# Kernel tuning notes

Measured on AMD Instinct MI355X. Metric: run time of the kernel, lower is better.

Reference implementation:

```python
"""Two-layer hybrid decoder trunk (parallel gated token mixers + ConvFFN + per-layer embeddings).

Inputs:
  x : (BATCH, SEQ, D_MODEL) residual-stream input
  p : (DEPTH, BATCH, SEQ, PLE_DIM) per-layer input embeddings
  parameters stacked over DEPTH (see setup_inputs)
Output:
  (BATCH, SEQ, D_MODEL) after the final RMSNorm.

Per layer:
  h = RMSNorm(x)
  [z_pool | z_u | z_v | z_gate_a | z_gate_b] = h @ W_in          (one combined input projection)
  A: causal multi-scale pooling (windows 2,4,8,16 over 4 channel groups, mean minus self,
     per-group linear map, per-channel scale) -> W_branch_a -> D_MODEL
  B: chunked causal spatial gating unit (chunks of 128, per-head masked lower-triangular
     128x128 position-mixing matrix + per-position bias, u * (W_s norm(v) + b)) -> W_branch_b
  x = x + (sigmoid(z_gate_a) * y_a + sigmoid(z_gate_b) * y_b) @ W_out
  x = x + ConvFFN(RMSNorm(x))   (up-proj, causal depthwise conv width 3, GELU-gated, down-proj)
  x = x + sigmoid(RMSNorm(x) @ W_ple_gate) * (p[i] @ W_ple)
"""
import jax, jax.numpy as jnp
from jax import lax


D_MODEL = 1024
BATCH = 2
SEQ = 8192
DEPTH = 2

POOL_WINDOWS = (2, 4, 8, 16)
POOL_GROUPS = len(POOL_WINDOWS)
POOL_WIDTH = D_MODEL
POOL_GROUP = POOL_WIDTH // POOL_GROUPS
SGU_CHUNK = 128
SGU_WIDTH = D_MODEL
SGU_HEADS = 8
SGU_HEAD_DIM = SGU_WIDTH // SGU_HEADS
N_BRANCHES = 2
IN_WIDTH = POOL_WIDTH + 2 * SGU_WIDTH + N_BRANCHES * D_MODEL
D_FF = 2816
CONV_WIDTH = 3
PLE_DIM = 256
EPS = 1e-6


def rmsnorm(x, g):
    xf = x.astype(jnp.float32)
    y = xf * lax.rsqrt(jnp.mean(xf * xf, axis=-1, keepdims=True) + EPS)
    return (y * g.astype(jnp.float32)).astype(x.dtype)


def pool_mixer(h, w_pool, pool_scale):
    T = h.shape[1]
    hf = h.astype(jnp.float32)
    c = jnp.cumsum(hf, axis=1)
    t = jnp.arange(T)
    outs = []
    for gi, w in enumerate(POOL_WINDOWS):
        sl = slice(gi * POOL_GROUP, (gi + 1) * POOL_GROUP)
        cg = c[..., sl]
        prev = jnp.pad(cg, ((0, 0), (w, 0), (0, 0)))[:, :T]
        cnt = jnp.minimum(t + 1, w).astype(jnp.float32)[None, :, None]
        outs.append((cg - prev) / cnt - hf[..., sl])
    pooled = jnp.stack(outs, axis=2).astype(h.dtype)
    y = jnp.einsum('btgc,gcd->btgd', pooled, w_pool)
    return y.reshape(h.shape) * pool_scale


def spatial_gating(z_uv, sgu_norm, w_spatial, b_spatial):
    B, T, _ = z_uv.shape
    z = jax.nn.gelu(z_uv, approximate=False)
    u, v = z[..., :SGU_WIDTH], z[..., SGU_WIDTH:]
    v = rmsnorm(v, sgu_norm)
    nc = T // SGU_CHUNK
    v = v.reshape(B, nc, SGU_CHUNK, SGU_HEADS, SGU_HEAD_DIM)
    mask = jnp.tril(jnp.ones((SGU_CHUNK, SGU_CHUNK), dtype=w_spatial.dtype))
    ws = w_spatial * mask[None]
    mixed = jnp.einsum('hts,bnshd->bnthd', ws, v)
    mixed = mixed + jnp.transpose(b_spatial)[None, None, :, :, None]
    return u * mixed.reshape(B, T, SGU_WIDTH)


def conv_ffn(h, w_up, conv_w, conv_b, w_down):
    T = h.shape[1]
    up = h @ w_up
    up_pad = jnp.pad(up, ((0, 0), (CONV_WIDTH - 1, 0), (0, 0)))
    conv = conv_b
    for k in range(CONV_WIDTH):
        conv = conv + conv_w[k] * up_pad[:, k:k + T]
    a, b = conv[..., :D_FF], conv[..., D_FF:]
    return (jax.nn.gelu(a, approximate=False) * b) @ w_down


def setup_inputs(seed: int = 0) -> dict:
    key = jax.random.key(seed)
    ks = jax.random.split(key, 24)
    f32 = jnp.float32
    L, D = DEPTH, D_MODEL

    def nrm(k, shape, scale):
        return jax.random.normal(k, shape, f32) * scale

    def gain(k, shape):
        return 1.0 + 0.05 * jax.random.normal(k, shape, f32)

    return {
        "x": nrm(ks[0], (BATCH, SEQ, D), 1.0),
        "p": nrm(ks[1], (DEPTH, BATCH, SEQ, PLE_DIM), 1.0),
        "mix_norm": gain(ks[2], (L, D)),
        "w_in": nrm(ks[3], (L, D, IN_WIDTH), D ** -0.5),
        "w_pool": nrm(ks[4], (L, POOL_GROUPS, POOL_GROUP, POOL_GROUP), POOL_GROUP ** -0.5),
        "pool_scale": gain(ks[5], (L, POOL_WIDTH)),
        "sgu_norm": gain(ks[6], (L, SGU_WIDTH)),
        "w_spatial": nrm(ks[7], (L, SGU_HEADS, SGU_CHUNK, SGU_CHUNK), 0.5 * SGU_CHUNK ** -0.5),
        "b_spatial": gain(ks[8], (L, SGU_HEADS, SGU_CHUNK)),
        "w_branch_a": nrm(ks[9], (L, POOL_WIDTH, D), POOL_WIDTH ** -0.5),
        "w_branch_b": nrm(ks[10], (L, SGU_WIDTH, D), SGU_WIDTH ** -0.5),
        "w_out": nrm(ks[11], (L, D, D), D ** -0.5),
        "ffn_norm": gain(ks[12], (L, D)),
        "w_up": nrm(ks[13], (L, D, 2 * D_FF), D ** -0.5),
        "conv_w": nrm(ks[14], (L, CONV_WIDTH, 2 * D_FF), CONV_WIDTH ** -0.5),
        "conv_b": nrm(ks[15], (L, 2 * D_FF), 0.02),
        "w_down": nrm(ks[16], (L, D_FF, D), D_FF ** -0.5),
        "ple_norm": gain(ks[17], (L, D)),
        "w_ple_gate": nrm(ks[18], (L, D, D), D ** -0.5),
        "w_ple": nrm(ks[19], (L, PLE_DIM, D), PLE_DIM ** -0.5),
        "final_norm": gain(ks[20], (D,)),
    }


def reference(x, p, mix_norm, w_in, w_pool, pool_scale, sgu_norm, w_spatial, b_spatial,
              w_branch_a, w_branch_b, w_out, ffn_norm, w_up, conv_w, conv_b, w_down,
              ple_norm, w_ple_gate, w_ple, final_norm):
    o_uv = POOL_WIDTH
    o_gate = POOL_WIDTH + 2 * SGU_WIDTH
    for i in range(DEPTH):
        h = rmsnorm(x, mix_norm[i])
        z = h @ w_in[i]
        z_pool = z[..., :o_uv]
        z_uv = z[..., o_uv:o_gate]
        z_gate = z[..., o_gate:]
        y_a = pool_mixer(z_pool, w_pool[i], pool_scale[i]) @ w_branch_a[i]
        y_b = spatial_gating(z_uv, sgu_norm[i], w_spatial[i], b_spatial[i]) @ w_branch_b[i]
        gates = jax.nn.sigmoid(z_gate.astype(jnp.float32)).astype(x.dtype)
        g_a, g_b = gates[..., :D_MODEL], gates[..., D_MODEL:]
        x = x + (g_a * y_a + g_b * y_b) @ w_out[i]
        h = rmsnorm(x, ffn_norm[i])
        x = x + conv_ffn(h, w_up[i], conv_w[i], conv_b[i], w_down[i])
        gate = jax.nn.sigmoid((rmsnorm(x, ple_norm[i]) @ w_ple_gate[i]).astype(jnp.float32)).astype(x.dtype)
        x = x + gate * (p[i] @ w_ple[i])
    return rmsnorm(x, final_norm)
```

## Files before the change

### kernel.hip

```cpp
#include <hip/hip_runtime.h>
#include <hip/hip_cooperative_groups.h>
#include <cstdio>
#include <cstdint>
namespace cg = cooperative_groups;

#define LAS __attribute__((address_space(3)))
typedef unsigned short bf16_t;
typedef short bf16x8 __attribute__((ext_vector_type(8)));
typedef float f32x4 __attribute__((ext_vector_type(4)));
typedef float f32x2 __attribute__((ext_vector_type(2)));
typedef unsigned u32x4 __attribute__((ext_vector_type(4)));
typedef unsigned u32x2 __attribute__((ext_vector_type(2)));

constexpr int M = 16384, SEQ = 8192, D = 1024, NIN = 5120, FF = 2816, NUP = 5632, PLE = 256;
constexpr float EPS = 1e-6f;
constexpr size_t MiB = 1u << 20;
constexpr size_t WS_SSQA = 0, WS_SSQB = 1 * MiB, WS_SSQV = 2 * MiB;
constexpr size_t WS_CTL = 3 * MiB, CTL_BYTES = 16384;
constexpr size_t WS_W = 4 * MiB;
constexpr size_t W_IN = WS_W, W_POOL = W_IN + (size_t)NIN * D * 2, W_A = W_POOL + (size_t)D * 256 * 2, W_B = W_A + (size_t)D * D * 2, W_O = W_B + (size_t)D * D * 2,
                 W_UP = W_O + (size_t)D * D * 2, W_DN = W_UP + (size_t)NUP * D * 2, W_PG = W_DN + (size_t)D * FF * 2, W_PLE = W_PG + (size_t)D * D * 2, W_S16 = W_PLE + (size_t)D * PLE * 2,
                 W_END = W_S16 + (size_t)8 * 128 * 128 * 2;
constexpr size_t WS_XB = 40 * MiB, WS_BIG = 72 * MiB, WS_END = 256 * MiB;
static_assert(W_END <= WS_XB, "weights fit");
// ... 98 lines not shown
        const int atype = u.pn >> 2;
        if (atype == 2) epi_act_store<1>(acc, rs, E.Z, NIN, row0, col0, E.ssqv + (size_t)((u.pn - 8) * 4 + wc) * M, true, fq);
        else epi_act_store<0>(acc, rs, E.Z, NIN, row0, col0, nullptr, false, fq);
    } else if (mode == MODE_POOL) {
        f32x4 sc[2][2];
#pragma unroll
        for (int bj = 0; bj < 2; ++bj) { sc[bj][0] = *(const f32x4*)(E.pool_scale + col0 + bj * 128); sc[bj][1] = *(const f32x4*)(E.pool_scale + col0 + bj * 128 + 4); }
#pragma unroll
        for (int ai = 0; ai < 2; ++ai)
#pragma unroll
            for (int m = 0; m < 4; ++m)
#pragma unroll
                for (int bj = 0; bj < 2; ++bj) *(u32x4*)(E.Z + (size_t)(row0 + ai * 128 + m * 16) * NIN + col0 + bj * 128) = pack8(acc[ai][bj][m][0] * sc[bj][0], acc[ai][bj][m][1] * sc[bj][1]);
    } else if (mode == MODE_YA) {
        u32x4 g[2][4][2];
#pragma unroll
        for (int ai = 0; ai < 2; ++ai)
#pragma unroll
            for (int m = 0; m < 4; ++m)
#pragma unroll
                for (int bj = 0; bj < 2; ++bj) g[ai][m][bj] = *(const u32x4*)(E.Z + (size_t)(row0 + ai * 128 + m * 16) * NIN + 3072 + col0 + bj * 128);
#pragma unroll
        for (int ai = 0; ai < 2; ++ai)
#pragma unroll
            for (int m = 0; m < 4; ++m)
#pragma unroll
                for (int bj = 0; bj < 2; ++bj) { const f32x4 v0 = acc[ai][bj][m][0], v1 = acc[ai][bj][m][1]; const u32x4 gg = g[ai][m][bj]; u32x4 w;
                    w.x = cvt_pk_bf16(v0[0] * sigm(bf_lo(gg.x)), v0[1] * sigm(bf_hi(gg.x))); w.y = cvt_pk_bf16(v0[2] * sigm(bf_lo(gg.y)), v0[3] * sigm(bf_hi(gg.y)));
                    w.z = cvt_pk_bf16(v1[0] * sigm(bf_lo(gg.z)), v1[1] * sigm(bf_hi(gg.z))); w.w = cvt_pk_bf16(v1[2] * sigm(bf_lo(gg.w)), v1[3] * sigm(bf_hi(gg.w)));
                    *(u32x4*)(E.Z + (size_t)(row0 + ai * 128 + m * 16) * NIN + 3072 + col0 + bj * 128) = w; }
    } else if (mode == MODE_YB) {
#pragma unroll
        for (int ai = 0; ai < 2; ++ai) { u32x4 g[4][2], c[4][2];
#pragma unroll
            for (int m = 0; m < 4; ++m)
#pragma unroll
                for (int bj = 0; bj < 2; ++bj) { const bf16_t* gp = E.Z + (size_t)(row0 + ai * 128 + m * 16) * NIN + 4096 + col0 + bj * 128; g[m][bj] = *(const u32x4*)gp; c[m][bj] = *(const u32x4*)(gp - 1024); }
#pragma unroll
            for (int m = 0; m < 4; ++m)
#pragma unroll
                for (int bj = 0; bj < 2; ++bj) { const f32x4 v0 = acc[ai][bj][m][0], v1 = acc[ai][bj][m][1]; const u32x4 gg = g[m][bj], cc = c[m][bj]; u32x4 w;
                    w.x = cvt_pk_bf16(bf_lo(cc.x) + v0[0] * sigm(bf_lo(gg.x)), bf_hi(cc.x) + v0[1] * sigm(bf_hi(gg.x))); w.y = cvt_pk_bf16(bf_lo(cc.y) + v0[2] * sigm(bf_lo(gg.y)), bf_hi(cc.y) + v0[3] * sigm(bf_hi(gg.y)));
                    w.z = cvt_pk_bf16(bf_lo(cc.z) + v1[0] * sigm(bf_lo(gg.z)), bf_hi(cc.z) + v1[1] * sigm(bf_hi(gg.z))); w.w = cvt_pk_bf16(bf_lo(cc.w) + v1[2] * sigm(bf_lo(gg.w)), bf_hi(cc.w) + v1[3] * sigm(bf_hi(gg.w)));
                    *(u32x4*)(E.Z + (size_t)(row0 + ai * 128 + m * 16) * NIN + 4096 + col0 + bj * 128) = w; }
            EPI_FENCE; }
    } else if (mode == MODE_E) {
#pragma unroll
        for (int ai = 0; ai < 2; ++ai)
#pragma unroll
            for (int m = 0; m < 4; ++m)
#pragma unroll
                for (int bj = 0; bj < 2; ++bj) *(u32x4*)(E.C16 + (size_t)(row0 + ai * 128 + m * 16) * D + col0 + bj * 128) = pack8(acc[ai][bj][m][0], acc[ai][bj][m][1]);
    } else if (mode == MODE_RES) {
        float* sslot = E.ssq_out + (size_t)(u.pn * 4 + wc) * M;
        u32x4 x[2][4][2];
#pragma unroll
        for (int ai = 0; ai < 2; ++ai)
#pragma unroll
            for (int m = 0; m < 4; ++m)
#pragma unroll
                for (int bj = 0; bj < 2; ++bj) x[ai][m][bj] = *(const u32x4*)(E.xin16 + (size_t)(row0 + ai * 128 + m * 16) * D + col0 + bj * 128);
#pragma unroll
        for (int ai = 0; ai < 2; ++ai) {
#pragma unroll
            for (int m = 0; m < 4; ++m) { const int row = row0 + ai * 128 + m * 16; float sq = 0.f;
#pragma unroll
                for (int bj = 0; bj < 2; ++bj) { const u32x4 xx = x[ai][m][bj];
                    const f32x4 x0 = (f32x4){bf_lo(xx.x), bf_hi(xx.x), bf_lo(xx.y), bf_hi(xx.y)} + acc[ai][bj][m][0], x1 = (f32x4){bf_lo(xx.z), bf_hi(xx.z), bf_lo(xx.w), bf_hi(xx.w)} + acc[ai][bj][m][1];
                    sq += sumsq8(x0, x1); *(u32x4*)(E.xout16 + (size_t)row * D + col0 + bj * 128) = pack8(x0, x1); }
                sq += __shfl_xor(sq, 16); sq += __shfl_xor(sq, 32); if (fq == 0) sslot[row] = sq; }
            EPI_FENCE; }
    } else {
        float rs[2][4]; epi_rstd(E.ssq_in, row0, fq, rs);
        float* sslot = E.ssq_out + (size_t)(u.pn * 4 + wc) * M;
#pragma unroll
        for (int ai = 0; ai < 2; ++ai)
#pragma unroll
            for (int mh = 0; mh < 2; ++mh) { u32x4 x[2][2], c[2][2];
#pragma unroll
                for (int mm = 0; mm < 2; ++mm)
#pragma unroll
                    for (int bj = 0; bj < 2; ++bj) { const size_t off = (size_t)(row0 + ai * 128 + (2 * mh + mm) * 16) * D + col0 + bj * 128; x[mm][bj] = *(const u32x4*)(E.xin16 + off); c[mm][bj] = *(const u32x4*)(E.C16 + off); }
#pragma unroll
                for (int mm = 0; mm < 2; ++mm) { const int m = 2 * mh + mm, row = row0 + ai * 128 + m * 16; float sq = 0.f;
#pragma unroll
                    for (int bj = 0; bj < 2; ++bj) { const u32x4 xx = x[mm][bj], cc = c[mm][bj];
                        const f32x4 c0 = (f32x4){bf_lo(cc.x), bf_hi(cc.x), bf_lo(cc.y), bf_hi(cc.y)}, c1 = (f32x4){bf_lo(cc.z), bf_hi(cc.z), bf_lo(cc.w), bf_hi(cc.w)};
                        f32x4 v0 = acc[ai][bj][m][0] * rs[ai][m], v1 = acc[ai][bj][m][1] * rs[ai][m];
#pragma unroll
                        for (int e = 0; e < 4; ++e) { v0[e] = sigm(v0[e]) * c0[e]; v1[e] = sigm(v1[e]) * c1[e]; }
                        const f32x4 x0 = (f32x4){bf_lo(xx.x), bf_hi(xx.x), bf_lo(xx.y), bf_hi(xx.y)} + v0, x1 = (f32x4){bf_lo(xx.z), bf_hi(xx.z), bf_lo(xx.w), bf_hi(xx.w)} + v1;
                        sq += sumsq8(x0, x1); *(u32x4*)(E.xout16 + (size_t)row * D + col0 + bj * 128) = pack8(x0, x1); }
                    sq += __shfl_xor(sq, 16); sq += __shfl_xor(sq, 32); if (fq == 0) sslot[row] = sq; }
                }
    }
}

__device__ __forceinline__ void gemm_phase(LAS unsigned char* lds, const Sched& S, const Epi& E) {
    int tid_ = threadIdx.x; asm volatile("" : "+v"(tid_));
    const int tid = tid_, wid = __builtin_amdgcn_readfirstlane(tid >> 6), lane = tid & 63, wr = wid >> 2, wc = wid & 3, fr = lane & 15, fq = lane >> 4;
    int R0, C0, R1, C1; stage_rc(tid * 16, R0, C0); stage_rc(tid * 16 + 8192, R1, C1);
    const int Rb0 = (R0 & ~31) + perm32(R0 & 31), Rb1 = (R1 & ~31) + perm32(R1 & 31);
    const size_t kstep = (size_t)(BK * 2);
    const unsigned ldsw = (unsigned)wid * 1024u;
    const int aoff = lds_byte(wr * 64 + fr, fq * 8), boff = lds_byte(wc * 32 + fr, fq * 8);
#define PG8_SA(b, h) (((b) * 2 + (h)) * HTB)
#define PG8_SB(b, h) ((4 + (b) * 2 + (h)) * HTB)
#define PG8_STAGE(bufoff, gbase, v0, v1) do { \
        __builtin_amdgcn_global_load_lds((const unsigned*)((const char*)(gbase) + (v0)), (LAS unsigned*)(lds + (bufoff) + ldsw), 16, 0, 0); \
        __builtin_amdgcn_global_load_lds((const unsigned*)((const char*)(gbase) + (v1)), (LAS unsigned*)(lds + (bufoff) + ldsw + 8192), 16, 0, 0); } while (0)
#define PG8_LDA(dst, b, h) do { _Pragma("unroll") for (int m = 0; m < 4; ++m) _Pragma("unroll") for (int k = 0; k < 2; ++k) dst[m][k] = *(const LAS bf16x8*)(lds + PG8_SA(b, h) + aoff + m * 2048 + k * 1024); } while (0)
#define PG8_LDB(dst, b, h) do { _Pragma("unroll") for (int n = 0; n < 2; ++n) _Pragma("unroll") for (int k = 0; k < 2; ++k) dst[n][k] = *(const LAS bf16x8*)(lds + PG8_SB(b, h) + boff + n * 2048 + k * 1024); } while (0)
#define PG8_MMA(ai, bj, At, Bt) do { __builtin_amdgcn_s_setprio(1); _Pragma("unroll") for (int m = 0; m < 4; ++m) _Pragma("unroll") for (int n = 0; n < 2; ++n) _Pragma("unroll") for (int k = 0; k < 2; ++k) \
        acc[ai][bj][m][n] = __builtin_amdgcn_mfma_f32_16x16x32_bf16(Bt[n][k], At[m][k], acc[ai][bj][m][n], 0, 0, 0); __builtin_amdgcn_s_setprio(0); } while (0)
#define PG8_WAIT_V(n) asm volatile("s_waitcnt vmcnt(" #n ")" ::: "memory")
#define PG8_WAIT_L(n) asm volatile("s_waitcnt lgkmcnt(" #n ")" ::: "memory")
#define PG8_BAR __builtin_amdgcn_s_barrier()
#define PG8_SCHED __builtin_amdgcn_sched_barrier(0)
    Unit cur, nxt; int ui = 0;
    if (!S.next(0, cur)) return;
    f32x4 acc[2][2][4][2];
#pragma unroll
    for (int a = 0; a < 2; ++a)
#pragma unroll
        for (int b = 0; b < 2; ++b)
#pragma unroll
            for (int m = 0; m < 4; ++m)
#pragma unroll
                for (int n = 0; n < 2; ++n) acc[a][b][m][n] = (f32x4){0.f, 0.f, 0.f, 0.f};
    bf16x8 At[4][2], B0[2][2], B1[2][2];
    const char* cA = cur.a; const char* cB = cur.b;
    const unsigned RA0 = R0 * 2, RA1 = R1 * 2, RB0 = Rb0 * 2, RB1 = Rb1 * 2, CC0 = C0 * 2, CC1 = C1 * 2;
#define PG8_STA(bufoff, gbase, ld) PG8_STAGE(bufoff, gbase, RA0 * (unsigned)(ld) + CC0, RA1 * (unsigned)(ld) + CC1)
#define PG8_STB(bufoff, gbase, ld) PG8_STAGE(bufoff, gbase, RB0 * (unsigned)(ld) + CC0, RB1 * (unsigned)(ld) + CC1)
    int lda = cur.lda, ldb = cur.ldb;
    { const size_t hA = (size_t)HALF * lda * 2, hB = (size_t)HALF * ldb * 2;
    PG8_STB(PG8_SB(0, 0), cB, ldb); PG8_STB(PG8_SB(0, 1), cB + hB, ldb); PG8_STA(PG8_SA(0, 0), cA, lda); PG8_STA(PG8_SA(0, 1), cA + hA, lda);
    if (wr == 1) PG8_BAR;
    PG8_WAIT_V(2); PG8_BAR;
    PG8_STB(PG8_SB(1, 0), cB + kstep, ldb); PG8_STA(PG8_SA(1, 0), cA + kstep, lda); PG8_STB(PG8_SB(1, 1), cB + hB + kstep, ldb);
    PG8_WAIT_V(6); PG8_BAR; }
    for (;;) {
        const bool has_next = S.next(ui + 1, nxt);
        const char* nA = has_next ? nxt.a : cA; const char* nB = has_next ? nxt.b : cB;
        const int nlda = has_next ? nxt.lda : lda, nldb = has_next ? nxt.ldb : ldb;
        const size_t hA = (size_t)HALF * lda * 2;
        const int nt = cur.nt;
        const int nt_main = has_next ? nt : nt - 2;
        for (int t = 0; t < nt_main; t += 2) {
            const bool last = (t == nt - 2);
            const char* a1 = cA + (size_t)(t + 1) * kstep;
            const char* a2 = last ? nA : cA + (size_t)(t + 2) * kstep; const char* b2 = last ? nB : cB + (size_t)(t + 2) * kstep;
            const char* a3 = a2 + kstep; const char* b3 = b2 + kstep;
            const int xlda = last ? nlda : lda, xldb = last ? nldb : ldb;
            const size_t xhA = (size_t)HALF * xlda * 2, xhB = (size_t)HALF * xldb * 2;
            PG8_LDB(B0, 0, 0); PG8_LDB(B1, 0, 1); PG8_SCHED; PG8_LDA(At, 0, 0); PG8_STA(PG8_SA(1, 1), a1 + hA, lda);
            PG8_WAIT_V(8); PG8_WAIT_L(0); PG8_BAR; PG8_MMA(0, 0, At, B0); PG8_MMA(0, 1, At, B1); PG8_BAR; PG8_SCHED;
            PG8_LDA(At, 0, 1); PG8_STB(PG8_SB(0, 0), b2, xldb); PG8_STB(PG8_SB(0, 1), b2 + xhB, xldb); PG8_STA(PG8_SA(0, 0), a2, xlda);
            PG8_WAIT_V(8); PG8_WAIT_L(0); PG8_BAR; PG8_MMA(1, 0, At, B0); PG8_MMA(1, 1, At, B1); PG8_BAR; PG8_SCHED;
            PG8_LDB(B0, 1, 0); PG8_LDB(B1, 1, 1); PG8_SCHED; PG8_LDA(At, 1, 0); PG8_STA(PG8_SA(0, 1), a2 + xhA, xlda);
            PG8_WAIT_V(8); PG8_WAIT_L(0); PG8_BAR; PG8_MMA(0, 0, At, B0); PG8_MMA(0, 1, At, B1); PG8_BAR; PG8_SCHED;
            PG8_LDA(At, 1, 1); PG8_STB(PG8_SB(1, 0), b3, xldb); PG8_STB(PG8_SB(1, 1), b3 + xhB, xldb); PG8_STA(PG8_SA(1, 0), a3, xlda);
            PG8_WAIT_V(8); PG8_WAIT_L(0); PG8_BAR; PG8_MMA(1, 0, At, B0); PG8_MMA(1, 1, At, B1); PG8_BAR; PG8_SCHED;
        }
        if (!has_next) {
            const char* a1 = cA + (size_t)(nt - 1) * kstep;
            PG8_LDB(B0, 0, 0); PG8_LDB(B1, 0, 1); PG8_SCHED; PG8_LDA(At, 0, 0); PG8_STA(PG8_SA(1, 1), a1 + hA, lda);
            PG8_WAIT_V(8); PG8_WAIT_L(0); PG8_BAR; PG8_MMA(0, 0, At, B0); PG8_MMA(0, 1, At, B1); PG8_BAR; PG8_SCHED;
            PG8_LDA(At, 0, 1);
            PG8_WAIT_V(2); PG8_WAIT_L(0); PG8_BAR; PG8_MMA(1, 0, At, B0); PG8_MMA(1, 1, At, B1); PG8_BAR; PG8_SCHED;
            PG8_LDB(B0, 1, 0); PG8_LDB(B1, 1, 1); PG8_SCHED; PG8_LDA(At, 1, 0);
            PG8_WAIT_V(0); PG8_WAIT_L(0); PG8_BAR; PG8_MMA(0, 0, At, B0); PG8_MMA(0, 1, At, B1); PG8_BAR; PG8_SCHED;
            PG8_LDA(At, 1, 1);
            PG8_WAIT_L(0); PG8_BAR; PG8_MMA(1, 0, At, B0); PG8_MMA(1, 1, At, B1); PG8_BAR; PG8_SCHED;
        }
        if (wr == 0) PG8_BAR;
        epi_run(E, acc, cur, wr, wc, fr, fq);
        if (!has_next) break;
#pragma unroll
        for (int a = 0; a < 2; ++a)
#pragma unroll
            for (int b = 0; b < 2; ++b)
#pragma unroll
                for (int m = 0; m < 4; ++m)
#pragma unroll
                    for (int n = 0; n < 2; ++n) acc[a][b][m][n] = (f32x4){0.f, 0.f, 0.f, 0.f};
        cur = nxt; cA = nA; cB = nB; lda = nlda; ldb = nldb; ++ui;
        if (wr == 1) PG8_BAR;
    }
#undef PG8_STA
#undef PG8_STB
    PG8_WAIT_V(0);
    PG8_BAR;
#undef PG8_SA
#undef PG8_SB
#undef PG8_STAGE
#undef PG8_LDA
#undef PG8_LDB
#undef PG8_MMA
#undef PG8_WAIT_V
#undef PG8_WAIT_L
#undef PG8_BAR
#undef PG8_SCHED
}

struct Params { const float* in[21]; float* out; unsigned char* ws; int ph_lo, ph_hi; };
typedef const __attribute__((address_space(4))) Params* KP;
__device__ __forceinline__ KP kparams() { KP k = (KP)__builtin_amdgcn_kernarg_segment_ptr(); asm volatile("" : "+s"(k)); return k; }
enum { I_X = 0, I_P, I_MIXN, I_WIN, I_WPOOL, I_PSCALE, I_SGUN, I_WSP, I_BSP, I_WA, I_WB, I_WO, I_FFNN, I_WUP, I_CONVW, I_CONVB, I_WDN, I_PLEN, I_WPG, I_WPLE, I_FINN };

__device__ __forceinline__ void transpose_item(const float* W, const float* gain, int K, int N, bf16_t* WT, int row_off, LAS float* scr, int item, int lane) {
    const int nblk = N / 32, kb = item / nblk, nb = item % nblk, k0 = 64 * kb, n0 = 32 * nb;
    float tv[32];
#pragma unroll
    for (int i = 0; i < 32; ++i) { const int kk = 2 * i + (lane >> 5); tv[i] = W[(size_t)(k0 + kk) * N + n0 + (lane & 31)]; }
    if (gain) {
#pragma unroll
        for (int i = 0; i < 32; ++i) tv[i] *= gain[k0 + 2 * i + (lane >> 5)]; }
#pragma unroll
    for (int i = 0; i < 32; ++i) scr[(2 * i + (lane >> 5)) * 33 + (lane & 31)] = tv[i];
    asm volatile("s_waitcnt lgkmcnt(0)" ::: "memory");
    const int c = lane & 7;
#pragma unroll
    for (int j = 0; j < 4; ++j) { const int n = (lane >> 3) + 8 * j; const LAS float* s = scr + (8 * c) * 33 + n;
        u32x4 o; o.x = cvt_pk_bf16(s[0 * 33], s[1 * 33]); o.y = cvt_pk_bf16(s[2 * 33], s[3 * 33]); o.z = cvt_pk_bf16(s[4 * 33], s[5 * 33]); o.w = cvt_pk_bf16(s[6 * 33], s[7 * 33]);
        *(u32x4*)(WT + (size_t)(row_off + n0 + n) * K + k0 + 8 * c) = o; }
    asm volatile("s_waitcnt lgkmcnt(0)" ::: "memory");
}

enum { WM_IN = 1, WM_POOL = 2, WM_A = 4, WM_B = 8, WM_O = 16, WM_UP = 32, WM_DN = 64, WM_PG = 128, WM_PLE = 256 };
__device__ __forceinline__ void prep_weights(KP kp, LAS unsigned char* lds, int l, int mask, int first_wg, int n_wg) {
    unsigned char* ws = kp->ws;
    int tid_ = threadIdx.x; asm volatile("" : "+v"(tid_));
    const int lane = tid_ & 63, wave = tid_ >> 6;
    if ((int)blockIdx.x < first_wg) return;
    LAS float* scr = (LAS float*)(lds + wave * 16384);
    const int gw = ((int)blockIdx.x - first_wg) * 8 + wave, NGW = n_wg * 8;
    constexpr int I_IN = (D / 64) * (NIN / 32), I_PL = (256 / 64) * (256 / 32), I_SQ = (D / 64) * (D / 32), I_UP = (D / 64) * (NUP / 32), I_DN = (FF / 64) * (D / 32), I_PE = (PLE / 64) * (D / 32);
    const int n_in = (mask & WM_IN) ? I_IN : 0, n_pl = (mask & WM_POOL) ? 4 * I_PL : 0, n_a = (mask & WM_A) ? I_SQ : 0, n_b = (mask & WM_B) ? I_SQ : 0, n_o = (mask & WM_O) ? I_SQ : 0,
              n_up = (mask & WM_UP) ? I_UP : 0, n_dn = (mask & WM_DN) ? I_DN : 0, n_pg = (mask & WM_PG) ? I_SQ : 0, n_pe = (mask & WM_PLE) ? I_PE : 0;
    const int nitems = n_in + n_pl + n_a + n_b + n_o + n_up + n_dn + n_pg + n_pe;
    for (int it = gw; it < nitems; it += NGW) {
        int r = it;
        if (r < n_in) { transpose_item(kp->in[I_WIN] + (size_t)l * D * NIN, kp->in[I_MIXN] + l * D, D, NIN, (bf16_t*)(ws + W_IN), 0, scr, r, lane); continue; } r -= n_in;
        if (r < n_pl) { const int g = r / I_PL; transpose_item(kp->in[I_WPOOL] + ((size_t)l * 4 + g) * 256 * 256, nullptr, 256, 256, (bf16_t*)(ws + W_POOL), g * 256, scr, r % I_PL, lane); continue; } r -= n_pl;
        if (r < n_a) { transpose_item(kp->in[I_WA] + (size_t)l * D * D, nullptr, D, D, (bf16_t*)(ws + W_A), 0, scr, r, lane); continue; } r -= n_a;
        if (r < n_b) { transpose_item(kp->in[I_WB] + (size_t)l * D * D, nullptr, D, D, (bf16_t*)(ws + W_B), 0, scr, r, lane); continue; } r -= n_b;
        if (r < n_o) { transpose_item(kp->in[I_WO] + (size_t)l * D * D, nullptr, D, D, (bf16_t*)(ws + W_O), 0, scr, r, lane); continue; } r -= n_o;
        if (r < n_up) { transpose_item(kp->in[I_WUP] + (size_t)l * D * NUP, kp->in[I_FFNN] + l * D, D, NUP, (bf16_t*)(ws + W_UP), 0, scr, r, lane); continue; } r -= n_up;
        if (r < n_dn) { transpose_item(kp->in[I_WDN] + (size_t)l * FF * D, nullptr, FF, D, (bf16_t*)(ws + W_DN), 0, scr, r, lane); continue; } r -= n_dn;
        if (r < n_pg) { transpose_item(kp->in[I_WPG] + (size_t)l * D * D, kp->in[I_PLEN] + l * D, D, D, (bf16_t*)(ws + W_PG), 0, scr, r, lane); continue; } r -= n_pg;
        transpose_item(kp->in[I_WPLE] + (size_t)l * PLE * D, nullptr, PLE, D, (bf16_t*)(ws + W_PLE), 0, scr, r, lane);
    }
}
__device__ __forceinline__ void prep_phase(KP kp, LAS unsigned char* lds, int l) {
    unsigned char* ws = kp->ws;
    prep_weights(kp, lds, l, WM_IN | WM_POOL, 0, gridDim.x);
    int tid_ = threadIdx.x; asm volatile("" : "+v"(tid_));
    const int tid = tid_, lane = tid & 63, wave = tid >> 6;
    const int gw = blockIdx.x * 8 + wave, NGW = gridDim.x * 8;
    { const float* wsp = kp->in[I_WSP] + (size_t)l * 8 * 128 * 128; bf16_t* o = (bf16_t*)(ws + W_S16);
      for (int i = blockIdx.x * 512 + tid; i < 8 * 128 * 128 / 2; i += gridDim.x * 512) { const int e = 2 * i, s = e & 127, t = (e >> 7) & 127;
          const f32x2 v = *(const f32x2*)(wsp + e); *(unsigned*)(o + e) = cvt_pk_bf16(s <= t ? v.x : 0.f, (s + 1) <= t ? v.y : 0.f); } }
    const float* xsrc = kp->in[I_X]; bf16_t* XB = (bf16_t*)(ws + ws_xb(0)); float* ssqa = (float*)(ws + WS_SSQA);
    if (l == 0) for (int m = gw; m < M; m += 4 * NGW) {
        f32x4 v[4][4];
#pragma unroll
        for (int r = 0; r < 4; ++r) { const int mm = m + r * NGW; if (mm < M) { const f32x4* xr = (const f32x4*)(xsrc + (size_t)mm * D) + lane;
#pragma unroll
            for (int j = 0; j < 4; ++j) v[r][j] = xr[64 * j]; } }
#pragma unroll
        for (int r = 0; r < 4; ++r) { const int mm = m + r * NGW; if (mm < M) { float sacc = 0.f;
#pragma unroll
            for (int j = 0; j < 4; ++j) sacc += (v[r][j].x * v[r][j].x + v[r][j].y * v[r][j].y) + (v[r][j].z * v[r][j].z + v[r][j].w * v[r][j].w);
            u32x2* o8 = (u32x2*)(XB + (size_t)mm * D) + lane;
#pragma unroll
            for (int j = 0; j < 4; ++j) { u32x2 w; w.x = cvt_pk_bf16(v[r][j].x, v[r][j].y); w.y = cvt_pk_bf16(v[r][j].z, v[r][j].w); o8[64 * j] = w; }
            const float tot = wave_sum(sacc); if (lane < 16) ssqa[(size_t)lane * M + mm] = (lane == 0) ? tot : 0.f; } }
    }
}

__device__ __forceinline__ void unpack8(const u32x4& r, float (&v)[8]) { v[0] = bf_lo(r.x); v[1] = bf_hi(r.x); v[2] = bf_lo(r.y); v[3] = bf_hi(r.y); v[4] = bf_lo(r.z); v[5] = bf_hi(r.z); v[6] = bf_lo(r.w); v[7] = bf_hi(r.w); }
__device__ __forceinline__ void sgu_phase(KP kp, LAS unsigned char* lds, int l) {
    unsigned char* ws = kp->ws; bf16_t* Z = (bf16_t*)(ws + ws_big(l)); const float* ssqv = (const float*)(ws + WS_SSQV); const bf16_t* ws16 = (const bf16_t*)(ws + W_S16);
    const float* bsp = kp->in[I_BSP] + l * 8 * 128; const float* gn = kp->in[I_SGUN] + l * D;
    int tid_ = threadIdx.x; asm volatile("" : "+v"(tid_));
    const int tid = tid_, wid = tid >> 6, lane = tid & 63, fr = lane & 15, fq = lane >> 4;
    LAS float* rsd = (LAS float*)(lds + 40960);
    const bool local_map = (gridDim.x == 256);
    int pm_ = 0, pn_ = 0;
    { const int c = blockIdx.x, wgid = (c % 8) * 32 + c / 8; pm_ = (wgid / 32) * 8 + ((wgid % 32) % 8); pn_ = (wgid % 32) / 8; }
    const int n_units = local_map ? 4 : (1024 - (int)blockIdx.x + (int)gridDim.x - 1) / (int)gridDim.x;
    for (int ui = 0; ui < n_units; ++ui) {
        const int u = local_map ? ((2 * pm_ + (ui >> 1)) * 8 + 2 * pn_ + (ui & 1)) : ((int)blockIdx.x + ui * (int)gridDim.x);
        const int h = u & 7, r0 = (u >> 3) * 128;
        if (tid < 128) { float s = 0.f;
#pragma unroll
            for (int j = 0; j < 16; ++j) s += ssqv[(size_t)j * M + r0 + tid];
            rsd[tid] = __builtin_amdgcn_rsqf(s * (1.0f / 1024.0f) + EPS); }
        __syncthreads();
        { const int dc = tid & 15; const f32x4 g0 = *(const f32x4*)(gn + h * 128 + dc * 8), g1 = *(const f32x4*)(gn + h * 128 + dc * 8 + 4);
#pragma unroll
          for (int j = 0; j < 4; ++j) { const int s = (tid >> 4) + 32 * j; const u32x4 raw = *(const u32x4*)(Z + (size_t)(r0 + s) * NIN + 2048 + h * 128 + dc * 8); const float r = rsd[s];
              LAS unsigned* dst = (LAS unsigned*)(lds + s * 260 + dc * 16);
              dst[0] = cvt_pk_bf16(bf_lo(raw.x) * r * g0.x, bf_hi(raw.x) * r * g0.y); dst[1] = cvt_pk_bf16(bf_lo(raw.y) * r * g0.z, bf_hi(raw.y) * r * g0.w);
              dst[2] = cvt_pk_bf16(bf_lo(raw.z) * r * g1.x, bf_hi(raw.z) * r * g1.y); dst[3] = cvt_pk_bf16(bf_lo(raw.w) * r * g1.z, bf_hi(raw.w) * r * g1.w); } }
        __syncthreads();
        const int kkmax = (16 * wid + 15) >> 5;
        bf16x8 wfa[4];
#pragma unroll
        for (int kk = 0; kk < 4; ++kk) wfa[kk] = (kk <= kkmax) ? *(const bf16x8*)(ws16 + (size_t)(h * 128 + 16 * wid + fr) * 128 + 32 * kk + 8 * fq) : (bf16x8){0, 0, 0, 0, 0, 0, 0, 0};
        const int t = 16 * wid + fr; const float bias = bsp[h * 128 + t]; bf16_t* up = Z + (size_t)(r0 + t) * NIN + 1024 + h * 128 + 4 * fq;
        u32x2 uu[8];
#pragma unroll
        for (int n = 0; n < 8; ++n) uu[n] = *(const u32x2*)(up + 16 * n);
        { const int w = 2 << (h >> 1), pc = tid & 15, pr = (tid >> 4) * 4, t0 = (r0 + pr) & (SEQ - 1);
          const bf16_t* src = Z + (size_t)(r0 + pr) * NIN + h * 128 + pc * 8;
          float ps[8];
#pragma unroll
          for (int e = 0; e < 8; ++e) ps[e] = 0.f;
          { u32x4 hw[15];
#pragma unroll
            for (int j = 1; j < 16; ++j) hw[j - 1] = (j < w && t0 - j >= 0) ? *(const u32x4*)(src - (size_t)j * NIN) : (u32x4){0u, 0u, 0u, 0u};
#pragma unroll
            for (int j = 0; j < 15; ++j) { float v[8]; unpack8(hw[j], v);
#pragma unroll
                for (int e = 0; e < 8; ++e) ps[e] += v[e]; } }
#pragma unroll
          for (int i = 0; i < 4; ++i) {
              float cur[8]; unpack8(*(const u32x4*)(src + (size_t)i * NIN), cur);
              const int t = t0 + i, n = (t + 1 < w) ? t + 1 : w; const float inv = 1.0f / (float)n;
              float o[8];
#pragma unroll
              for (int e = 0; e < 8; ++e) { ps[e] += cur[e]; o[e] = ps[e] * inv - cur[e]; }
              u32x4 ov; ov.x = cvt_pk_bf16(o[0], o[1]); ov.y = cvt_pk_bf16(o[2], o[3]); ov.z = cvt_pk_bf16(o[4], o[5]); ov.w = cvt_pk_bf16(o[6], o[7]);
              *(u32x4*)(Z + (size_t)(r0 + pr + i) * NIN + 2048 + h * 128 + pc * 8) = ov;
              if (t - w + 1 >= 0) { float old[8]; unpack8(*(const u32x4*)(src + (ptrdiff_t)(i - w + 1) * NIN), old);
#pragma unroll
                  for (int e = 0; e < 8; ++e) ps[e] -= old[e]; }
          } }
        f32x4 acc[8];
#pragma unroll
        for (int n = 0; n < 8; ++n) acc[n] = (f32x4){0.f, 0.f, 0.f, 0.f};
#pragma unroll
        for (int kk = 0; kk < 4; ++kk) {
            if (kk <= kkmax) {
#pragma unroll
                for (int n = 0; n < 8; ++n) { const LAS unsigned short* vp = (const LAS unsigned short*)(lds + (32 * kk + 8 * fq) * 260 + 2 * (16 * n + fr)); bf16x8 vf;
#pragma unroll
                    for (int e = 0; e < 8; ++e) vf[e] = (short)vp[e * 130];
                    acc[n] = __builtin_amdgcn_mfma_f32_16x16x32_bf16(vf, wfa[kk], acc[n], 0, 0, 0); }
            }
        }
#pragma unroll
        for (int n = 0; n < 8; ++n) { u32x2 w;
            const f32x2 ua = gelu_pk((f32x2){bf_lo(uu[n].x), bf_hi(uu[n].x)}), ub = gelu_pk((f32x2){bf_lo(uu[n].y), bf_hi(uu[n].y)});
            w.x = cvt_pk_bf16(ua.x * (acc[n][0] + bias), ua.y * (acc[n][1] + bias)); w.y = cvt_pk_bf16(ub.x * (acc[n][2] + bias), ub.y * (acc[n][3] + bias));
            *(u32x2*)(up + 16 * n) = w; }
        __syncthreads();
    }
}

__device__ __forceinline__ void conv_phase(KP kp, int l, int a0t, int na) {
    const bf16_t* UPP = (const bf16_t*)(kp->ws + ws_big(l)); bf16_t* ACT = (bf16_t*)(kp->ws + ws_big(l) + 96 * MiB);
    const float* cw = kp->in[I_CONVW] + (size_t)l * 3 * NUP; const float* cb = kp->in[I_CONVB] + (size_t)l * NUP;
    const int nchunk = na * 32, ldu = 2 * na * 256, total = (M / 8) * nchunk, NT = gridDim.x * 512;
    int tid_ = threadIdx.x; asm volatile("" : "+v"(tid_));
    for (int idx = blockIdx.x * 512 + tid_; idx < total; idx += NT) {
        const int chunk = idx % nchunk, row0 = (idx / nchunk) * 8, t0 = row0 & (SEQ - 1), ca = chunk * 8, j = a0t * 256 + ca;
        float wa[3][8], wb[3][8], ba[8], bb[8];
#pragma unroll
        for (int k = 0; k < 3; ++k) { const float* wk = cw + (size_t)k * NUP + j; const f32x4 a0 = *(const f32x4*)wk, a1 = *(const f32x4*)(wk + 4), b0 = *(const f32x4*)(wk + FF), b1 = *(const f32x4*)(wk + FF + 4);
#pragma unroll
            for (int e = 0; e < 4; ++e) { wa[k][e] = a0[e]; wa[k][4 + e] = a1[e]; wb[k][e] = b0[e]; wb[k][4 + e] = b1[e]; } }
        { const f32x4 a0 = *(const f32x4*)(cb + j), a1 = *(const f32x4*)(cb + j + 4), b0 = *(const f32x4*)(cb + FF + j), b1 = *(const f32x4*)(cb + FF + j + 4);
#pragma unroll
          for (int e = 0; e < 4; ++e) { ba[e] = a0[e]; ba[4 + e] = a1[e]; bb[e] = b0[e]; bb[4 + e] = b1[e]; } }
        const bf16_t* src = UPP + (size_t)row0 * ldu + ca;
        u32x4 ra[10], rb[10];
#pragma unroll
        for (int i = 0; i < 10; ++i) { if (i >= 2 || t0 > 0) { ra[i] = *(const u32x4*)(src + (ptrdiff_t)(i - 2) * ldu); rb[i] = *(const u32x4*)(src + (ptrdiff_t)(i - 2) * ldu + na * 256); }
                                       else { ra[i] = (u32x4){0u, 0u, 0u, 0u}; rb[i] = (u32x4){0u, 0u, 0u, 0u}; } }
#pragma unroll
        for (int i = 0; i < 8; ++i) {
            float va[8], vb[8];
#pragma unroll
            for (int e = 0; e < 8; ++e) { va[e] = ba[e]; vb[e] = bb[e]; }
#pragma unroll
            for (int k = 0; k < 3; ++k) { float xa[8], xb[8]; unpack8(ra[i + k], xa); unpack8(rb[i + k], xb);
#pragma unroll
                for (int e = 0; e < 8; ++e) { va[e] += wa[k][e] * xa[e]; vb[e] += wb[k][e] * xb[e]; } }
            u32x4 o; { f32x2 gg;
                gg = gelu_pk((f32x2){va[0], va[1]}); o.x = cvt_pk_bf16(gg.x * vb[0], gg.y * vb[1]); gg = gelu_pk((f32x2){va[2], va[3]}); o.y = cvt_pk_bf16(gg.x * vb[2], gg.y * vb[3]);
                gg = gelu_pk((f32x2){va[4], va[5]}); o.z = cvt_pk_bf16(gg.x * vb[4], gg.y * vb[5]); gg = gelu_pk((f32x2){va[6], va[7]}); o.w = cvt_pk_bf16(gg.x * vb[6], gg.y * vb[7]); }
            *(u32x4*)(ACT + (size_t)(row0 + i) * FF + j) = o;
        }
    }
}

__device__ __forceinline__ void pb_convert(KP kp, int l, int first_wg, int n_wg) {
    const float* src = kp->in[I_P] + (size_t)l * M * PLE; bf16_t* PB = (bf16_t*)(kp->ws + ws_big(l) + 80 * MiB);
    const int NT = n_wg * 512;
    int tid_ = threadIdx.x; asm volatile("" : "+v"(tid_));
    if ((int)blockIdx.x < first_wg) return;
    for (int idx = ((int)blockIdx.x - first_wg) * 512 + tid_; idx < M * PLE / 8; idx += 4 * NT) {
        f32x4 a[4], b[4];
#pragma unroll
        for (int q = 0; q < 4; ++q) { const int i2 = idx + q * NT; if (i2 < M * PLE / 8) { a[q] = *(const f32x4*)(src + (size_t)i2 * 8); b[q] = *(const f32x4*)(src + (size_t)i2 * 8 + 4); } }
#pragma unroll
        for (int q = 0; q < 4; ++q) { const int i2 = idx + q * NT; if (i2 < M * PLE / 8) {
            u32x4 o; o.x = cvt_pk_bf16(a[q].x, a[q].y); o.y = cvt_pk_bf16(a[q].z, a[q].w); o.z = cvt_pk_bf16(b[q].x, b[q].y); o.w = cvt_pk_bf16(b[q].z, b[q].w);
            *(u32x4*)(PB + (size_t)i2 * 8) = o; } }
    }
}

__device__ __forceinline__ void final_phase(KP kp, const float* ssq, const bf16_t* XF) {
    int tid_ = threadIdx.x; asm volatile("" : "+v"(tid_));
    const int tid = tid_, lane = tid & 63, wave = tid >> 6, gw = blockIdx.x * 8 + wave, NGW = gridDim.x * 8;
    const float* g = kp->in[I_FINN];
    f32x4 gv[2][2];
#pragma unroll
    for (int j = 0; j < 2; ++j) { gv[j][0] = *(const f32x4*)(g + (lane + 64 * j) * 8); gv[j][1] = *(const f32x4*)(g + (lane + 64 * j) * 8 + 4); }
    for (int m = gw; m < M; m += 4 * NGW) {
        float pp[4]; u32x4 v[4][2];
#pragma unroll
        for (int r = 0; r < 4; ++r) { const int mm = m + r * NGW; pp[r] = 0.f;
            if (mm < M) { pp[r] = (lane < 16) ? ssq[(size_t)lane * M + mm] : 0.f;
#pragma unroll
                for (int j = 0; j < 2; ++j) v[r][j] = *((const u32x4*)(XF + (size_t)mm * D) + lane + 64 * j); } }
#pragma unroll
        for (int r = 0; r < 4; ++r) { const int mm = m + r * NGW; if (mm < M) {
            const float rs = __builtin_amdgcn_rsqf(wave_sum(pp[r]) * (1.0f / 1024.0f) + EPS); float* orow = kp->out + (size_t)mm * D;
#pragma unroll
            for (int j = 0; j < 2; ++j) { const u32x4 xx = v[r][j];
                *(f32x4*)(orow + (lane + 64 * j) * 8) = (f32x4){bf_lo(xx.x), bf_hi(xx.x), bf_lo(xx.y), bf_hi(xx.y)} * rs * gv[j][0];
                *(f32x4*)(orow + (lane + 64 * j) * 8 + 4) = (f32x4){bf_lo(xx.z), bf_hi(xx.z), bf_lo(xx.w), bf_hi(xx.w)} * rs * gv[j][1]; } } }
    }
}

#define XB_TMO      128
#define XB_XCNT(j)  (256  + 64 * (j))
#define XB_XSUB(j)  (1280 + 64 * (j))
#define XB_XGEN(j)  (2304 + 64 * (j))
#define XB_TOP      3328
#define XB_TOPGEN   3392
#define XCD_BAR_WORDS 3456
#define XB_SPIN_CAP (1u << 18)

__device__ __forceinline__ unsigned xb_ld(unsigned* p)              { return __hip_atomic_load(p, __ATOMIC_RELAXED, __HIP_MEMORY_SCOPE_AGENT); }
__device__ __forceinline__ unsigned xb_add(unsigned* p, unsigned v) { return __hip_atomic_fetch_add(p, v, __ATOMIC_RELAXED, __HIP_MEMORY_SCOPE_AGENT); }
__device__ __forceinline__ unsigned xb_xcc_id() { return (unsigned)__builtin_amdgcn_s_getreg((3 << 11) | 20) & 0xFu; }
#define XB_SPIN(cond, bar) do { unsigned _sp = 0; while (cond) { __builtin_amdgcn_s_sleep(1); \
    if ((++_sp & 255u) == 0u) { if (xb_ld(&(bar)[XB_TMO])) break; if (_sp > XB_SPIN_CAP) { atomicAdd(&(bar)[XB_TMO], 1u); break; } } } } while (0)

struct XcdBarrier {
    unsigned* bar; unsigned x;
    volatile LAS unsigned* st;
};

__device__ __forceinline__ XcdBarrier xcd_barrier_post(unsigned* bar, volatile LAS unsigned* st) {
    XcdBarrier b; b.bar = bar; b.x = xb_xcc_id(); b.st = st;
    if (threadIdx.x == 0) (void)xb_add(&bar[XB_XCNT(b.x)], 1u);
    return b;
}
__device__ __forceinline__ void xcd_barrier_complete(unsigned* bar, unsigned x, unsigned& nloc, unsigned& nx) {
    const unsigned G = gridDim.x * gridDim.y * gridDim.z;
    unsigned sum, cnt, mine, sp = 0u;
    for (;;) {
        sum = 0u; cnt = 0u; mine = 0u;
#pragma unroll
        for (unsigned j = 0; j < 16; ++j) { const unsigned c = xb_ld(&bar[XB_XCNT(j)]); sum += c; cnt += (c > 0u) ? 1u : 0u; mine = (j == x) ? c : mine; }
        if (sum == G) break;
        __builtin_amdgcn_s_sleep(1);
        if ((++sp & 255u) == 0u) { if (xb_ld(&bar[XB_TMO])) break; if (sp > XB_SPIN_CAP) { atomicAdd(&bar[XB_TMO], 1u); break; } }
    }
    nloc = mine > 0u ? mine : 1u; nx = cnt > 0u ? cnt : 1u;
}

__device__ __forceinline__ void xcd_barrier(const XcdBarrier& b) {
    asm volatile("s_waitcnt vmcnt(0)" ::: "memory");
    __syncthreads();
    if (threadIdx.x == 0) {
        unsigned* bar = b.bar;
        __builtin_amdgcn_s_waitcnt(0);
        unsigned nloc = b.st[0], nx = b.st[1];
        if (nloc == 0u) { xcd_barrier_complete(bar, b.x, nloc, nx); b.st[0] = nloc; b.st[1] = nx; }
        const unsigned old = xb_add(&bar[XB_XSUB(b.x)], 1u);
        const unsigned gen = old / nloc;
        if (old + 1u == (gen + 1u) * nloc) {
            __builtin_amdgcn_fence(__ATOMIC_RELEASE, "agent");
            asm volatile("s_waitcnt vmcnt(0)" ::: "memory");
            const unsigned og = xb_add(&bar[XB_TOP], 1u);
            const unsigned tg = og / nx;
            __builtin_amdgcn_fence(__ATOMIC_ACQUIRE, "agent");
            if (og + 1u == (tg + 1u) * nx) xb_add(&bar[XB_TOPGEN], 1u);
            else XB_SPIN(xb_ld(&bar[XB_TOPGEN]) == tg, bar);
            xb_add(&bar[XB_XGEN(b.x)], 1u);
            asm volatile("s_waitcnt vmcnt(0)" ::: "memory");
        } else {
            __builtin_amdgcn_fence(__ATOMIC_ACQUIRE, "agent");
            XB_SPIN(xb_ld(&bar[XB_XGEN(b.x)]) == gen, bar);
            asm volatile("s_waitcnt vmcnt(0)" ::: "memory");
        }
    }
    __syncthreads();
}


constexpr int PH_PER_LAYER = 13, N_PHASES = 2 * PH_PER_LAYER + 1;
__global__ void __launch_bounds__(512) fwd_kernel(Params p) {
    extern __shared__ __attribute__((aligned(16))) unsigned char lds_raw[];
    LAS unsigned char* lds = (LAS unsigned char*)lds_raw;
    cg::grid_group grid = cg::this_grid();
    if (threadIdx.x < 64) ((LAS unsigned*)(lds + 131072))[threadIdx.x] = 0u;
    __syncthreads();
    XcdBarrier xbar = xcd_barrier_post((unsigned*)(kparams()->ws + WS_CTL), (volatile LAS unsigned*)(lds + 131072 + 64));
    for (int ph = p.ph_lo; ph < p.ph_hi; ++ph) {
        KP kp = kparams();
        unsigned char* ws = kp->ws;
        const int l_ = ph / PH_PER_LAYER;
        bf16_t* Z = (bf16_t*)(ws + ws_big(l_)); bf16_t* XB = (bf16_t*)(ws + ws_xb(l_));
        float* ssqA = (float*)(ws + WS_SSQA); float* ssqB = (float*)(ws + WS_SSQB);
        const int l = ph / PH_PER_LAYER, k = ph % PH_PER_LAYER;
        if (ph == N_PHASES - 1) { final_phase(kp, ssqA, (const bf16_t*)(ws + ws_big(1) + 96 * MiB)); break; }
        float* sa = (l == 0) ? ssqA : ssqB; float* sb = (l == 0) ? ssqB : ssqA;
        bool is_gemm = false;
        Sched S; Epi E;
        S.nsub = 1; S.nN = 4; S.G = gridDim.x; S.c = blockIdx.x;
        S.s0 = SubG{nullptr, nullptr, D, D, D, MODE_RES, 0, 1 << 30, 0}; S.s1 = S.s0;
        E.Z = Z; E.out16 = Z; E.ld16 = NIN; E.ssq_in = sa; E.ssq_out = sb; E.ssqv = (float*)(ws + WS_SSQV);
        E.xin16 = XB; E.xout16 = XB; E.pool_scale = kp->in[I_PSCALE] + l * D; E.C16 = (bf16_t*)(ws + ws_big(l) + 8 * MiB);
        switch (k) {
        case 0: prep_phase(kp, lds, l); break;
        case 1: S.nN = 20; S.s0 = SubG{XB, (const bf16_t*)(ws + W_IN), D, D, D, MODE_IN, 0, 1 << 30, 0}; E.ssq_in = sa; is_gemm = true; break;
        case 2: sgu_phase(kp, lds, l); break;
        case 3: break;
        case 4: S.nN = 4; S.s0 = SubG{Z + 2048, (const bf16_t*)(ws + W_POOL), NIN, 256, 256, MODE_POOL, 256, 1 << 30, 0}; is_gemm = true; break;
        case 5: S.nN = 4; S.nsub = 2; S.s0 = SubG{Z, (const bf16_t*)(ws + W_A), NIN, D, D, MODE_YA, 0, 1 << 30, 0};
                S.s1 = SubG{Z + 1024, (const bf16_t*)(ws + W_B), NIN, D, D, MODE_YB, 0, 1 << 30, 0}; is_gemm = true; break;
        case 6: S.nN = 4; S.s0 = SubG{Z + 4096, (const bf16_t*)(ws + W_O), NIN, D, D, MODE_RES, 0, 1 << 30, 0};
                E.ssq_out = sb; is_gemm = true; break;
        case 7: S.nN = 12; S.s0 = SubG{XB, (const bf16_t*)(ws + W_UP), D, D, D, MODE_UP, 0, 6, 5}; E.ssq_in = sb; E.out16 = (bf16_t*)(ws + ws_big(l)); E.ld16 = 3072; is_gemm = true; break;
        case 8: conv_phase(kp, l, 0, 6); break;
        case 9: S.nN = 10; S.s0 = SubG{XB, (const bf16_t*)(ws + W_UP) + (size_t)6 * 256 * D, D, D, D, MODE_UP, 0, 5, 6}; E.ssq_in = sb; E.out16 = (bf16_t*)(ws + ws_big(l)); E.ld16 = 2560; is_gemm = true; break;
        case 10: conv_phase(kp, l, 6, 5); break;
        case 11:
                 S.nN = 4; S.s0 = SubG{(const bf16_t*)(ws + ws_big(l) + 96 * MiB), (const bf16_t*)(ws + W_DN), FF, FF, FF, MODE_RES, 0, 1 << 30, 0}; E.ssq_out = sa; is_gemm = true; break;
        case 12: S.nN = 4; S.nsub = 2; S.s0 = SubG{(const bf16_t*)(ws + ws_big(l) + 80 * MiB), (const bf16_t*)(ws + W_PLE), PLE, PLE, PLE, MODE_E, 0, 1 << 30, 0};
                 S.s1 = SubG{XB, (const bf16_t*)(ws + W_PG), D, D, D, MODE_PLE, 0, 1 << 30, 0}; E.ssq_in = sa; E.ssq_out = sb; E.xout16 = (l == 0) ? (bf16_t*)(ws + ws_xb(1)) : (bf16_t*)(ws + ws_big(1) + 96 * MiB); is_gemm = true; break;
        }
        const bool side_first = (k == 9) ? true : (((blockIdx.x >> 3) & 1) != 0);
#define SIDE_WORK() do { \
        if (k == 4) prep_weights(kp, lds, l, WM_A | WM_B | WM_O, 0, gridDim.x); \
        if (k == 6) prep_weights(kp, lds, l, WM_UP, 0, gridDim.x); \
        if (k == 9) { const int G = gridDim.x; prep_weights(kp, lds, l, WM_DN | WM_PG | WM_PLE, G / 2, G - G / 2); pb_convert(kp, l, G / 2, G - G / 2); } } while (0)
        if (side_first && (k == 4 || k == 6 || k == 9)) { SIDE_WORK(); asm volatile("s_waitcnt lgkmcnt(0)" ::: "memory"); __syncthreads(); }
        if (is_gemm) gemm_phase(lds, S, E);
        if (!side_first && (k == 4 || k == 6 || k == 9)) SIDE_WORK();
#undef SIDE_WORK
        if (ph + 1 < p.ph_hi && k != 3) { xcd_barrier(xbar); if (p.ph_lo < 0) grid.sync(); }
    }
}

extern "C" void kernel_launch(void* const* d_in, const int* in_sizes, int n_in, void* d_out, int out_size, void* d_ws, size_t ws_size, hipStream_t stream) {
    static int grid = 0;
    if (grid == 0) {
        if (n_in != 21 || out_size != M * D || ws_size < WS_END) { fprintf(stderr, "kernel_launch: unexpected problem (n_in %d out %d ws %zu)\n", n_in, out_size, ws_size); grid = -1; return; }
        int dev = 0, cus = 0, per_cu = 0;
        hipGetDevice(&dev); hipDeviceGetAttribute(&cus, hipDeviceAttributeMultiprocessorCount, dev);
        if (hipFuncSetAttribute((const void*)fwd_kernel, hipFuncAttributeMaxDynamicSharedMemorySize, LDS_BYTES) != hipSuccess) { fprintf(stderr, "kernel_launch: hipFuncSetAttribute failed\n"); grid = -1; return; }
        if (hipOccupancyMaxActiveBlocksPerMultiprocessor(&per_cu, (const void*)fwd_kernel, 512, LDS_BYTES) != hipSuccess || per_cu < 1) { fprintf(stderr, "kernel_launch: occupancy query %d\n", per_cu); per_cu = 1; }
        (void)hipGetLastError();
        grid = cus * (per_cu > 1 ? 1 : per_cu);
    }
    if (grid < 0) return;
    if (hipMemsetAsync((char*)d_ws + WS_CTL, 0, CTL_BYTES, stream) != hipSuccess) { fprintf(stderr, "kernel_launch: memset failed\n"); return; }
    Params p{};
    for (int i = 0; i < 21; ++i) p.in[i] = (const float*)d_in[i];
    p.out = (float*)d_out; p.ws = (unsigned char*)d_ws; p.ph_lo = 0; p.ph_hi = N_PHASES;
    void* args[] = {&p};
    hipError_t e = hipLaunchCooperativeKernel((const void*)fwd_kernel, dim3(grid), dim3(512), args, LDS_BYTES, stream);
    if (e != hipSuccess) fprintf(stderr, "cooperative launch failed: %s (grid %d)\n", hipGetErrorString(e), grid);
}
```

Before: 1.531 ms.

## Use XOR-swizzled LDS layout with ds_read_tr16 for SGU transposed operand loads

The normalized-v tile in the spatial-gating phase is now stored in LDS with 128-bit writes into an XOR-swizzled row layout instead of a padded 260-byte stride. The MFMA A-operand is then gathered with two ds_read_tr16_b64 transposing reads in place of eight scalar 16-bit LDS loads. The goal is fewer LDS instructions and fewer bank conflicts. Separately, the p-to-bf16 conversion loop and the final RMSNorm loop get less unrolling (1 and 2 rows instead of 4) and drop their bounds checks, which assumes the work divides evenly across the grid.

```diff
diff --git a/kernel.hip b/kernel.hip
--- a/kernel.hip
+++ b/kernel.hip
@@ -424,9 +424,9 @@
         { const int dc = tid & 15; const f32x4 g0 = *(const f32x4*)(gn + h * 128 + dc * 8), g1 = *(const f32x4*)(gn + h * 128 + dc * 8 + 4);
 #pragma unroll
           for (int j = 0; j < 4; ++j) { const int s = (tid >> 4) + 32 * j; const u32x4 raw = *(const u32x4*)(Z + (size_t)(r0 + s) * NIN + 2048 + h * 128 + dc * 8); const float r = rsd[s];
-              LAS unsigned* dst = (LAS unsigned*)(lds + s * 260 + dc * 16);
-              dst[0] = cvt_pk_bf16(bf_lo(raw.x) * r * g0.x, bf_hi(raw.x) * r * g0.y); dst[1] = cvt_pk_bf16(bf_lo(raw.y) * r * g0.z, bf_hi(raw.y) * r * g0.w);
-              dst[2] = cvt_pk_bf16(bf_lo(raw.z) * r * g1.x, bf_hi(raw.z) * r * g1.y); dst[3] = cvt_pk_bf16(bf_lo(raw.w) * r * g1.z, bf_hi(raw.w) * r * g1.w); } }
+              u32x4 wv; wv.x = cvt_pk_bf16(bf_lo(raw.x) * r * g0.x, bf_hi(raw.x) * r * g0.y); wv.y = cvt_pk_bf16(bf_lo(raw.y) * r * g0.z, bf_hi(raw.y) * r * g0.w);
+              wv.z = cvt_pk_bf16(bf_lo(raw.z) * r * g1.x, bf_hi(raw.z) * r * g1.y); wv.w = cvt_pk_bf16(bf_lo(raw.w) * r * g1.z, bf_hi(raw.w) * r * g1.w);
+              *(LAS u32x4*)(lds + 256 * s + 16 * (dc ^ (((s & 3) << 2) | ((s >> 2) & 3)))) = wv; } }
         __syncthreads();
         const int kkmax = (16 * wid + 15) >> 5;
         bf16x8 wfa[4];
@@ -468,9 +468,12 @@
         for (int kk = 0; kk < 4; ++kk) {
             if (kk <= kkmax) {
 #pragma unroll
-                for (int n = 0; n < 8; ++n) { const LAS unsigned short* vp = (const LAS unsigned short*)(lds + (32 * kk + 8 * fq) * 260 + 2 * (16 * n + fr)); bf16x8 vf;
-#pragma unroll
-                    for (int e = 0; e < 8; ++e) vf[e] = (short)vp[e * 130];
+                for (int n = 0; n < 8; ++n) {
+                    const int q_ = fr >> 2, p_ = fr & 3, rowb = 32 * kk + 8 * fq + q_, chb = 2 * n + (p_ >> 1);
+                    const int a0 = 256 * rowb + 16 * (chb ^ ((q_ << 2) | ((2 * fq) & 3))) + 8 * (p_ & 1), a1 = 256 * (rowb + 4) + 16 * (chb ^ ((q_ << 2) | ((2 * fq + 1) & 3))) + 8 * (p_ & 1);
+                    typedef short s16x4_t __attribute__((ext_vector_type(4)));
+                    const s16x4_t lo = __builtin_amdgcn_ds_read_tr16_b64_v4i16((LAS s16x4_t*)(lds + a0)), hi = __builtin_amdgcn_ds_read_tr16_b64_v4i16((LAS s16x4_t*)(lds + a1));
+                    const bf16x8 vf = (bf16x8){lo[0], lo[1], lo[2], lo[3], hi[0], hi[1], hi[2], hi[3]};
                     acc[n] = __builtin_amdgcn_mfma_f32_16x16x32_bf16(vf, wfa[kk], acc[n], 0, 0, 0); }
             }
         }
@@ -525,14 +528,10 @@
     const int NT = n_wg * 512;
     int tid_ = threadIdx.x; asm volatile("" : "+v"(tid_));
     if ((int)blockIdx.x < first_wg) return;
-    for (int idx = ((int)blockIdx.x - first_wg) * 512 + tid_; idx < M * PLE / 8; idx += 4 * NT) {
-        f32x4 a[4], b[4];
-#pragma unroll
-        for (int q = 0; q < 4; ++q) { const int i2 = idx + q * NT; if (i2 < M * PLE / 8) { a[q] = *(const f32x4*)(src + (size_t)i2 * 8); b[q] = *(const f32x4*)(src + (size_t)i2 * 8 + 4); } }
-#pragma unroll
-        for (int q = 0; q < 4; ++q) { const int i2 = idx + q * NT; if (i2 < M * PLE / 8) {
-            u32x4 o; o.x = cvt_pk_bf16(a[q].x, a[q].y); o.y = cvt_pk_bf16(a[q].z, a[q].w); o.z = cvt_pk_bf16(b[q].x, b[q].y); o.w = cvt_pk_bf16(b[q].z, b[q].w);
-            *(u32x4*)(PB + (size_t)i2 * 8) = o; } }
+    for (int idx = ((int)blockIdx.x - first_wg) * 512 + tid_; idx < M * PLE / 8; idx += NT) {
+        const f32x4 a = *(const f32x4*)(src + (size_t)idx * 8), b = *(const f32x4*)(src + (size_t)idx * 8 + 4);
+        u32x4 o; o.x = cvt_pk_bf16(a.x, a.y); o.y = cvt_pk_bf16(a.z, a.w); o.z = cvt_pk_bf16(b.x, b.y); o.w = cvt_pk_bf16(b.z, b.w);
+        *(u32x4*)(PB + (size_t)idx * 8) = o;
     }
 }
 
@@ -543,20 +542,19 @@
     f32x4 gv[2][2];
 #pragma unroll
     for (int j = 0; j < 2; ++j) { gv[j][0] = *(const f32x4*)(g + (lane + 64 * j) * 8); gv[j][1] = *(const f32x4*)(g + (lane + 64 * j) * 8 + 4); }
-    for (int m = gw; m < M; m += 4 * NGW) {
-        float pp[4]; u32x4 v[4][2];
-#pragma unroll
-        for (int r = 0; r < 4; ++r) { const int mm = m + r * NGW; pp[r] = 0.f;
-            if (mm < M) { pp[r] = (lane < 16) ? ssq[(size_t)lane * M + mm] : 0.f;
-#pragma unroll
-                for (int j = 0; j < 2; ++j) v[r][j] = *((const u32x4*)(XF + (size_t)mm * D) + lane + 64 * j); } }
-#pragma unroll
-        for (int r = 0; r < 4; ++r) { const int mm = m + r * NGW; if (mm < M) {
-            const float rs = __builtin_amdgcn_rsqf(wave_sum(pp[r]) * (1.0f / 1024.0f) + EPS); float* orow = kp->out + (size_t)mm * D;
+    for (int m = gw; m < M; m += 2 * NGW) {
+        const int m1 = m + NGW;
+        const float p0 = (lane < 16) ? ssq[(size_t)lane * M + m] : 0.f, p1 = (lane < 16) ? ssq[(size_t)lane * M + m1] : 0.f;
+        u32x4 v[2][2];
+#pragma unroll
+        for (int j = 0; j < 2; ++j) { v[0][j] = *((const u32x4*)(XF + (size_t)m * D) + lane + 64 * j); v[1][j] = *((const u32x4*)(XF + (size_t)m1 * D) + lane + 64 * j); }
+        const float rs0 = __builtin_amdgcn_rsqf(wave_sum(p0) * (1.0f / 1024.0f) + EPS), rs1 = __builtin_amdgcn_rsqf(wave_sum(p1) * (1.0f / 1024.0f) + EPS);
+#pragma unroll
+        for (int r = 0; r < 2; ++r) { const float rs = r ? rs1 : rs0; float* orow = kp->out + (size_t)(r ? m1 : m) * D;
 #pragma unroll
             for (int j = 0; j < 2; ++j) { const u32x4 xx = v[r][j];
                 *(f32x4*)(orow + (lane + 64 * j) * 8) = (f32x4){bf_lo(xx.x), bf_hi(xx.x), bf_lo(xx.y), bf_hi(xx.y)} * rs * gv[j][0];
-                *(f32x4*)(orow + (lane + 64 * j) * 8 + 4) = (f32x4){bf_lo(xx.z), bf_hi(xx.z), bf_lo(xx.w), bf_hi(xx.w)} * rs * gv[j][1]; } } }
+                *(f32x4*)(orow + (lane + 64 * j) * 8 + 4) = (f32x4){bf_lo(xx.z), bf_hi(xx.z), bf_lo(xx.w), bf_hi(xx.w)} * rs * gv[j][1]; } }
     }
 }
 
```

New measurement: 1.514 ms (median of 2 runs). About the same (-1.1%).
